# Kernel optimization log

Measured on AMD Instinct MI355X. Metric: run time of the kernel, lower is better.

Reference implementation:

```python
import math
import jax, jax.numpy as jnp
from jax import lax
import numpy as np

D_MODEL = 1024
BATCH = 2
SEQ = 8192
DEPTH = 4
DEC_BATCH = 128
DEC_SEQ = 1
PAST_LEN = 8192

F32 = jnp.float32
A_HEADS = 4
A_QK = 64
A_V = 128
A_WIDTH = A_HEADS * A_V
B_HEADS = 8
B_P = 64
B_WIDTH = B_HEADS * B_P
B_GROUPS = 2
B_STATE = 128
CONV_W = 4
B_CONV_DIM = B_WIDTH + 2 * B_GROUPS * B_STATE
C_HEADS = 8
C_KV = 2
C_HD = 64
C_WIDTH = C_HEADS * C_HD
WINDOW = 128
ROPE_THETA = 10000.0
D_MIX = A_WIDTH + B_WIDTH + C_WIDTH
CHUNK = 64
NORM_EPS = 1e-6
IN_SIZES = (A_HEADS * A_QK, A_HEADS * A_QK, A_WIDTH, A_WIDTH, A_WIDTH, A_HEADS, A_HEADS,
            B_WIDTH, B_CONV_DIM, B_HEADS,
            C_WIDTH, C_KV * C_HD, C_KV * C_HD, C_WIDTH)
D_IN = 2 * A_HEADS * A_QK + 3 * A_WIDTH + 2 * A_HEADS + B_WIDTH + B_CONV_DIM + B_HEADS + 2 * C_WIDTH + 2 * C_KV * C_HD


def _rmsnorm(x, w):
    xf = x.astype(F32)
    y = xf * lax.rsqrt(jnp.mean(xf * xf, axis=-1, keepdims=True) + NORM_EPS)
    return (y * w.astype(F32)).astype(x.dtype)


def _split(x, sizes):
    return jnp.split(x, np.cumsum(sizes)[:-1].tolist(), axis=-1)


def _rope(x, pos):
    half = x.shape[-1] // 2
    inv = ROPE_THETA ** (-jnp.arange(half, dtype=F32) / half)
    ang = pos.astype(F32)[:, None] * inv[None, :]
    cos = jnp.cos(ang)[None, :, None, :]
    sin = jnp.sin(ang)[None, :, None, :]
    xf = x.astype(F32)
    x1, x2 = xf[..., :half], xf[..., half:]
    return jnp.concatenate([x1 * cos - x2 * sin, x2 * cos + x1 * sin], axis=-1).astype(x.dtype)


def _sink_softmax(s, sink):
    sink = sink.astype(F32)
    m = jnp.maximum(jnp.max(s, axis=-1, keepdims=True), sink)
    e = jnp.exp(s - m)
    return e / (jnp.sum(e, axis=-1, keepdims=True) + jnp.exp(sink - m))


def _mlstm(q, k, v, ig, fg, C0, n0, m0):
    N, T, H, DK = q.shape
    DV = v.shape[-1]
    L = math.gcd(T, CHUNK)
    NC = T // L
    q = q.astype(F32).reshape(N, NC, L, H, DK)
    k = (k.astype(F32) * (DK ** -0.5)).reshape(N, NC, L, H, DK)
    v = v.astype(F32).reshape(N, NC, L, H, DV)
    ig = ig.reshape(N, NC, L, H)
    b = jnp.cumsum(jax.nn.log_sigmoid(fg).reshape(N, NC, L, H), axis=2)
    bL = b[:, :, -1]
    g = bL[:, :, None] - b + ig
    m_loc = jnp.max(g, axis=2)
    w = jnp.exp(g - m_loc[:, :, None])
    C_loc = jnp.einsum('nclh,nclhv,nclhk->nchvk', w, v, k)
    n_loc = jnp.einsum('nclh,nclhk->nchk', w, k)

    def step(carry, inp):
        C, n, m = carry
        Cl, nl, ml, bl = inp
        m_new = jnp.maximum(bl + m, ml)
        sp = jnp.exp(bl + m - m_new)
        sl = jnp.exp(ml - m_new)
        C_new = sp[..., None, None] * C + sl[..., None, None] * Cl
        n_new = sp[..., None] * n + sl[..., None] * nl
        return (C_new, n_new, m_new), (C, n, m)

    xs = (jnp.moveaxis(C_loc, 1, 0), jnp.moveaxis(n_loc, 1, 0), jnp.moveaxis(m_loc, 1, 0), jnp.moveaxis(bL, 1, 0))
    (Cf, nf, mf), (Cs, ns, ms) = lax.scan(step, (C0.astype(F32), n0.astype(F32), m0.astype(F32)), xs)
    Cs = jnp.moveaxis(Cs, 0, 1)
    ns = jnp.moveaxis(ns, 0, 1)
    ms = jnp.moveaxis(ms, 0, 1)
    causal = (jnp.arange(L)[:, None] >= jnp.arange(L)[None, :])[:, :, None]
    dmat = jnp.where(causal, b[:, :, :, None] - b[:, :, None] + ig[:, :, None], -jnp.inf)
    inter = b + ms[:, :, None]
    m_t = jnp.maximum(inter, jnp.max(dmat, axis=3))
    s = jnp.exp(dmat - m_t[:, :, :, None]) * jnp.einsum('ncthk,ncshk->nctsh', q, k)
    si = jnp.exp(inter - m_t)
    num = jnp.einsum('nctsh,ncshv->ncthv', s, v) + si[..., None] * jnp.einsum('nchvk,ncthk->ncthv', Cs, q)
    den = jnp.sum(s, axis=3) + si * jnp.einsum('nchk,ncthk->ncth', ns, q)
    h = num / jnp.maximum(jnp.abs(den), jnp.exp(-m_t))[..., None]
    return h.reshape(N, T, H, DV), Cf, nf, mf


def _causal_conv(u, buf, w, b):
    T = u.shape[1]
    full = jnp.concatenate([buf.astype(u.dtype), u], axis=1)
    acc = b
    for j in range(CONV_W):
        acc = acc + full[:, j:j + T] * w[j]
    return jax.nn.silu(acc), full[:, T:]


def _ssd(x, dt, A, Bm, Cm, h0):
    N, T, H, P = x.shape
    G, S = Bm.shape[2], Bm.shape[3]
    E = H // G
    L = math.gcd(T, CHUNK)
    NC = T // L
    x = x.astype(F32).reshape(N, NC, L, G, E, P)
    dt = dt.reshape(N, NC, L, G, E)
    Bm = Bm.astype(F32).reshape(N, NC, L, G, S)
    Cm = Cm.astype(F32).reshape(N, NC, L, G, S)
    a = jnp.cumsum(dt * A.reshape(G, E), axis=2)
    aL = a[:, :, -1]
    h_loc = jnp.einsum('nclge,nclgep,nclgs->ncgeps', jnp.exp(aL[:, :, None] - a) * dt, x, Bm)

    def step(h, inp):
        hl, al = inp
        return jnp.exp(al)[..., None, None] * h + hl, h

    hf, hs = lax.scan(step, h0.astype(F32).reshape(N, G, E, P, S),
                      (jnp.moveaxis(h_loc, 1, 0), jnp.moveaxis(aL, 1, 0)))
    hs = jnp.moveaxis(hs, 0, 1)
    causal = (jnp.arange(L)[:, None] >= jnp.arange(L)[None, :])[:, :, None, None]
    decay = jnp.exp(jnp.where(causal, a[:, :, :, None] - a[:, :, None], -jnp.inf))
    cb = jnp.einsum('nctgs,ncugs->nctug', Cm, Bm)
    wmat = decay * cb[..., None] * dt[:, :, None]
    y = jnp.einsum('nctuge,ncugep->nctgep', wmat, x) + \
        jnp.einsum('nctgs,ncgeps->nctgep', Cm, hs) * jnp.exp(a)[..., None]
    return y.reshape(N, T, H, P), hf.reshape(N, H, P, S)


def _swa_prompt(q, k, v, sinks):
    N, T, HQ, Dh = q.shape
    HK = k.shape[2]
    G = HQ // HK
    Bk = WINDOW
    NB = T // Bk
    q = q.reshape(N, NB, Bk, HK, G, Dh)
    k = k.reshape(N, NB, Bk, HK, Dh)
    v = v.reshape(N, NB, Bk, HK, Dh)
    pad = ((0, 0), (1, 0), (0, 0), (0, 0), (0, 0))
    kk = jnp.concatenate([jnp.pad(k, pad)[:, :-1], k], axis=2)
    vv = jnp.concatenate([jnp.pad(v, pad)[:, :-1], v], axis=2)
    s = jnp.einsum('nbqhgd,nbkhd->nbhgqk', q, kk).astype(F32) * (Dh ** -0.5)
    qpos = jnp.arange(NB)[:, None, None] * Bk + jnp.arange(Bk)[None, :, None]
    kpos = jnp.arange(NB)[:, None, None] * Bk - Bk + jnp.arange(2 * Bk)[None, None, :]
    delta = qpos - kpos
    mask = (delta >= 0) & (delta < WINDOW) & (kpos >= 0)
    s = jnp.where(mask[None, :, None, None], s, -jnp.inf)
    p = _sink_softmax(s, sinks.reshape(HK, G)[:, :, None, None])
    o = jnp.einsum('nbhgqk,nbkhd->nbqhgd', p.astype(vv.dtype), vv)
    return o.reshape(N, T, HQ, Dh)


def _swa_decode(q, k, v, kc, vc, sinks):
    N, T, HQ, Dh = q.shape
    HK = k.shape[2]
    G = HQ // HK
    Wc = kc.shape[1]
    kk = jnp.concatenate([kc.astype(k.dtype), k], axis=1)
    vv = jnp.concatenate([vc.astype(v.dtype), v], axis=1)
    s = jnp.einsum('nqhgd,nkhd->nhgqk', q.reshape(N, T, HK, G, Dh), kk).astype(F32) * (Dh ** -0.5)
    delta = (Wc + jnp.arange(T))[:, None] - jnp.arange(Wc + T)[None, :]
    mask = (delta >= 0) & (delta < WINDOW)
    s = jnp.where(mask, s, -jnp.inf)
    p = _sink_softmax(s, sinks.reshape(HK, G)[:, :, None, None])
    o = jnp.einsum('nhgqk,nkhd->nqhgd', p.astype(vv.dtype), vv).reshape(N, T, HQ, Dh)
    return o, kk[:, -Wc:], vv[:, -Wc:]


def _layer(x, pos, conv_buf, ssm_h, C0, n0, m0, kc, vc,
           norm_w, w_in, a_ib, a_fb, a_nw, conv_w, conv_b, dt_bias, A_log, D_skip, b_nw,
           qn_w, kn_w, sinks, w_out):
    N, T, _ = x.shape
    u = _rmsnorm(x, norm_w) @ w_in
    (aq, ak, av, ao, az, ai, af, bz, bxbc, bdt, cq, ck, cv, cz) = _split(u, IN_SIZES)
    ha, C1, n1, m1 = _mlstm(aq.reshape(N, T, A_HEADS, A_QK), ak.reshape(N, T, A_HEADS, A_QK),
                            av.reshape(N, T, A_HEADS, A_V),
                            ai.astype(F32) + a_ib.astype(F32), af.astype(F32) + a_fb.astype(F32), C0, n0, m0)
    ha = _rmsnorm(ha, a_nw.reshape(A_HEADS, A_V)).reshape(N, T, A_WIDTH)
    ya = (ha * jax.nn.sigmoid(ao.astype(F32)) * jax.nn.silu(az.astype(F32))).astype(x.dtype)
    xbc, conv1 = _causal_conv(bxbc, conv_buf, conv_w, conv_b)
    bx, bB, bC = _split(xbc, (B_WIDTH, B_GROUPS * B_STATE, B_GROUPS * B_STATE))
    dt = jax.nn.softplus(bdt.astype(F32) + dt_bias.astype(F32))
    A = -jnp.exp(A_log.astype(F32))
    bx = bx.reshape(N, T, B_HEADS, B_P)
    yb, h1 = _ssd(bx, dt, A, bB.reshape(N, T, B_GROUPS, B_STATE), bC.reshape(N, T, B_GROUPS, B_STATE), ssm_h)
    yb = yb + D_skip.astype(F32)[:, None] * bx.astype(F32)
    gb = (yb.reshape(N, T, B_WIDTH) * jax.nn.silu(bz.astype(F32))).reshape(N, T, B_GROUPS, B_WIDTH // B_GROUPS)
    yb = _rmsnorm(gb, b_nw.reshape(B_GROUPS, B_WIDTH // B_GROUPS)).reshape(N, T, B_WIDTH).astype(x.dtype)
    q = _rope(_rmsnorm(cq.reshape(N, T, C_HEADS, C_HD), qn_w), pos)
    k = _rope(_rmsnorm(ck.reshape(N, T, C_KV, C_HD), kn_w), pos)
    v = cv.reshape(N, T, C_KV, C_HD)
    if kc is None:
        o = _swa_prompt(q, k, v, sinks)
        k1, v1 = k[:, -WINDOW:], v[:, -WINDOW:]
    else:
        o, k1, v1 = _swa_decode(q, k, v, kc, vc, sinks)
    yc = (o.reshape(N, T, C_WIDTH).astype(F32) * jax.nn.silu(cz.astype(F32))).astype(x.dtype)
    y = jnp.concatenate([ya, yb, yc], axis=-1) @ w_out
    return x + y.astype(x.dtype), (C1, n1, m1, h1, conv1, k1, v1)


def setup_inputs(seed: int = 0) -> dict:
    key = jax.random.key(seed)
    ks = jax.random.split(key, 26)

    def nrm(k, shape, scale):
        return scale * jax.random.normal(k, shape, F32)

    win = min(WINDOW, PAST_LEN)
    dt0 = jnp.exp(jax.random.uniform(ks[16], (DEPTH, B_HEADS), F32, math.log(1e-3), math.log(1e-1)))
    return {
        'x_prompt': nrm(ks[0], (BATCH, SEQ, D_MODEL), 1.0),
# ... rest of the reference not shown
```

## Files before the change

kernel.hip:

```cpp
#include <hip/hip_runtime.h>
#include <hip/hip_cooperative_groups.h>
#include <cstdio>
#include <cstdint>
namespace cg = cooperative_groups;

#ifndef REP_SYNC
#define REP_SYNC 1
#endif
#ifndef REP_P1
#define REP_P1 1
#endif
#ifndef REP_P2
#define REP_P2 1
#endif
#ifndef REP_P3
#define REP_P3 1
#endif
#ifndef REP_P0
#define REP_P0 1
#endif
#ifndef REP_P4
#define REP_P4 1
#endif
#ifndef RT_SAMPLE
// ... 474 lines not shown
    u32x4 raw[11];
#pragma unroll
    for (int r = 0; r < 11; ++r) {
        const int t2 = tt0 + r - 3;
        const u32x4 v = *(const u32x4*)(u + (size_t)(seq0 + (t2 >= 0 ? t2 : 0)) * NIN + C_BX + ch);
        const unsigned msk = t2 >= 0 ? 0xffffffffu : 0u;
        raw[r] = (u32x4){v[0] & msk, v[1] & msk, v[2] & msk, v[3] & msk};
    }
#pragma unroll
    for (int r = 0; r < 11; ++r) {
        float x[8]; unpack8(raw[r], x);
#pragma unroll
        for (int jj = 0; jj < 4; ++jj) {
            const int t = r - jj;
            if (t >= 0 && t < 8) {
#pragma unroll
                for (int j = 0; j < 8; ++j) o[t][j] += x[j] * w[jj][j];
            }
        }
    }
#pragma unroll
    for (int t = 0; t < 8; ++t)
#pragma unroll
        for (int j = 0; j < 8; ++j) o[t][j] = siluf_(o[t][j]);
}

__device__ __forceinline__ void mlstm_local(lptr lds, const Ctx& X, int l, int task, int tid) {
    const int h = task & 3, c = (task >> 2) & 127, n = task >> 9;
    const int lane = tid & 63, wave = tid >> 6, fr = lane & 15, fq = lane >> 4;
    const int row0 = n * SEQ + c * 64, nh = n * 4 + h;
    lptr VwT = lds;
    lptr KT = lds + 18432;
    LAS float* wv = (LAS float*)(lds + 27648);
    u32x4 vraw[2], kraw;
#pragma unroll
    for (int it = 0; it < 2; ++it) { const int p = tid + it * NT, tok = p >> 4, v8 = (p & 15) * 8; vraw[it] = *(const u32x4*)(XU + (size_t)(row0 + tok) * NIN + C_AV + h * 128 + v8); }
    { const int tok = tid >> 3, k8 = (tid & 7) * 8; kraw = *(const u32x4*)(XU + (size_t)(row0 + tok) * NIN + C_AK + h * 64 + k8); }
    if (wave == 0) {
        const bf16_t* ur = XU + (size_t)(row0 + lane) * NIN;
        const float fg = bf2f(ur[C_AF + h]) + XPAR(P_AFB)[l * 4 + h], ig = bf2f(ur[C_AI + h]) + XPAR(P_AIB)[l * 4 + h];
        const float b = wave_scan_sum(logsigf_(fg), lane);
        const float bl = __shfl(b, 63);
        const float g = bl - b + ig;
        const float ml = wave_max(g);
        wv[lane] = __expf(g - ml);
        if (lane == 0) { XML[nh * 128 + c] = ml; XBL[nh * 128 + c] = bl; }
    }
    __syncthreads();
#pragma unroll
    for (int it = 0; it < 2; ++it) {
        const int p = tid + it * NT, tok = p >> 4, v8 = (p & 15) * 8;
        float x[8]; unpack8(vraw[it], x);
        const float w = wv[tok];
#pragma unroll
        for (int j = 0; j < 8; ++j) *(LAS bf16_t*)(VwT + (((v8 + j) * 72 + tok) << 1)) = (bf16_t)f2bf(x[j] * w);
    }
    {
        const int tok = tid >> 3, k8 = (tid & 7) * 8;
        float x[8]; unpack8(kraw, x);
#pragma unroll
        for (int j = 0; j < 8; ++j) *(LAS bf16_t*)(KT + (((k8 + j) * 72 + tok) << 1)) = (bf16_t)f2bf(x[j] * 0.125f);
    }
    __syncthreads();
    {
        bf16_t* dst = (bf16_t*)XMC + ((size_t)nh * 128 + c) * 8192;
        bf16x8 b0 = lds_frag(VwT, 16 * wave + fr, fq * 8, 72), b1 = lds_frag(VwT, 16 * wave + fr, 32 + fq * 8, 72);
#pragma unroll
        for (int mt = 0; mt < 4; ++mt) {
            f32x4 acc = {0.f, 0.f, 0.f, 0.f};
            acc = mfma16(lds_frag(KT, 16 * mt + fr, fq * 8, 72), b0, acc);
            acc = mfma16(lds_frag(KT, 16 * mt + fr, 32 + fq * 8, 72), b1, acc);
            { u32x2 w; w[0] = pk2(acc[0], acc[1]); w[1] = pk2(acc[2], acc[3]); *(u32x2*)(dst + (16 * wave + fr) * 64 + 16 * mt + 4 * fq) = w; }
        }
    }
    if (tid < 64) {
        float s = 0.f;
#pragma unroll 8
        for (int t = 0; t < 64; ++t) s += bf2f(*(const LAS bf16_t*)(KT + ((tid * 72 + t) << 1))) * wv[t];
        XMN[((size_t)nh * 128 + c) * 64 + tid] = s;
    }
    __syncthreads();
}

__device__ __forceinline__ void ssd_local(lptr lds, const Ctx& X, int l, int task, int tid) {
    const int g = task & 1, c = (task >> 1) & 127, n = task >> 8;
    const int lane = tid & 63, wave = tid >> 6, fr = lane & 15, fq = lane >> 4;
    const int seq0 = n * SEQ, row0 = seq0 + c * 64;
    lptr XwT = lds;
    lptr BT = lds + 36864;
    LAS float* wl = (LAS float*)(lds + 55296);
    {
        const float* cw = XPAR(P_CW) + l * 4096; const float* cb = XPAR(P_CB) + l * 1024;
        const int cg = lane;
        float o[8][8];
        {
            const int cgc = cg < 48 ? cg : 47;
            const int ch = cgc < 32 ? g * 256 + cgc * 8 : 512 + g * 128 + (cgc - 32) * 8;
            conv8x8(XU, seq0, c * 64 + 8 * wave, ch, cw, cb, o);
        }
    if (wave < 4) {
        const int hh = 4 * g + wave;
        const float dt = softplusf_(bf2f(XU[(size_t)(row0 + lane) * NIN + C_BDT + hh]) + XPAR(P_DTB)[l * 8 + hh]);
        const float A = -__expf(XPAR(P_ALOG)[l * 8 + hh]);
        const float a = wave_scan_sum(dt * A, lane);
        const float aL = __shfl(a, 63);
        wl[wave * 64 + lane] = __expf(aL - a) * dt;
        if (lane == 0) XSA[(n * 8 + hh) * 128 + c] = aL;
    }
    __syncthreads();
        if (cg < 48) {
            if (cg < 32) {
                float wt[8];
#pragma unroll
                for (int t = 0; t < 8; ++t) wt[t] = wl[(cg >> 3) * 64 + 8 * wave + t];
#pragma unroll
                for (int jx = 0; jx < 8; ++jx) {
                    float v[8];
#pragma unroll
                    for (int t = 0; t < 8; ++t) v[t] = o[t][jx] * wt[t];
                    *(LAS u32x4*)(XwT + (((cg * 8 + jx) * 72 + 8 * wave) << 1)) = pack8(v);
                }
            } else {
#pragma unroll
                for (int jx = 0; jx < 8; ++jx) {
                    float v[8];
#pragma unroll
                    for (int t = 0; t < 8; ++t) v[t] = o[t][jx];
                    *(LAS u32x4*)(BT + ((((cg - 32) * 8 + jx) * 72 + 8 * wave) << 1)) = pack8(v);
                }
            }
        }
    }
    __syncthreads();
    {
        const int hl = wave >> 1, ph = wave & 1, hh = 4 * g + hl;
        bf16_t* dst = (bf16_t*)XSH + ((size_t)(n * 8 + hh) * 128 + c) * 8192;
        bf16x8 bx[2][2];
#pragma unroll
        for (int ntl = 0; ntl < 2; ++ntl)
#pragma unroll
            for (int kk = 0; kk < 2; ++kk) bx[ntl][kk] = lds_frag(XwT, hl * 64 + ph * 32 + ntl * 16 + fr, kk * 32 + fq * 8, 72);
#pragma unroll
        for (int mt = 0; mt < 8; ++mt) {
            bf16x8 a0 = lds_frag(BT, 16 * mt + fr, fq * 8, 72), a1 = lds_frag(BT, 16 * mt + fr, 32 + fq * 8, 72);
#pragma unroll
            for (int ntl = 0; ntl < 2; ++ntl) {
                f32x4 acc = {0.f, 0.f, 0.f, 0.f};
                acc = mfma16(a0, bx[ntl][0], acc); acc = mfma16(a1, bx[ntl][1], acc);
                { u32x2 w; w[0] = pk2(acc[0], acc[1]); w[1] = pk2(acc[2], acc[3]); *(u32x2*)(dst + (ph * 32 + ntl * 16 + fr) * 128 + 16 * mt + 4 * fq) = w; }
            }
        }
    }
    __syncthreads();
}

__device__ __forceinline__ void swa_prompt(lptr lds, const Ctx& X, int l, int task, int tid) {
    const int kvh = task & 1, qb = (task >> 1) & 63, n = task >> 7;
    const int lane = tid & 63, wave = tid >> 6, fr = lane & 15, fq = lane >> 4;
    const int seq0 = n * SEQ;
    lptr Kn = lds;
    lptr Vt = lds + 36864;
    lptr Pw = lds + 70656 + wave * 8448;
    const float* knw = XPAR(P_KNW) + l * 64; const float* qnw = XPAR(P_QNW) + l * 64;
#pragma unroll
    for (int it = 0; it < 2; ++it) {
        const int item = tid + it * NT, j = item >> 2, qd = item & 3, t = qb * 128 - 128 + j;
        float o1[8], o2[8];
        {
            const int tc = t >= 0 ? t : 0;
            const bf16_t* kr = XU + (size_t)(seq0 + tc) * NIN + C_CK + kvh * 64;
            float x1[8], x2[8]; unpack8(*(const u32x4*)(kr + qd * 8), x1); unpack8(*(const u32x4*)(kr + 32 + qd * 8), x2);
            float ss = 0.f;
#pragma unroll
            for (int jj = 0; jj < 8; ++jj) ss += x1[jj] * x1[jj] + x2[jj] * x2[jj];
            ss += __shfl_xor(ss, 1); ss += __shfl_xor(ss, 2);
            const float rs = rsqrtf(ss * (1.f / 64.f) + EPS);
            const f32x4* cs = (const f32x4*)(XROPE + ((size_t)tc * 32 + qd * 8) * 2);
            f32x4 csv[4];
#pragma unroll
            for (int q4 = 0; q4 < 4; ++q4) csv[q4] = cs[q4];
            const float zm = t >= 0 ? 1.f : 0.f;
#pragma unroll
            for (int jj = 0; jj < 8; ++jj) {
                const float a = x1[jj] * rs * knw[qd * 8 + jj], b = x2[jj] * rs * knw[32 + qd * 8 + jj], co = csv[jj >> 1][(jj & 1) * 2], si = csv[jj >> 1][(jj & 1) * 2 + 1];
                o1[jj] = (a * co - b * si) * zm; o2[jj] = (b * co + a * si) * zm;
            }
        }
        *(LAS u32x4*)(Kn + ((j * 72 + qd * 8) << 1)) = pack8(o1);
        *(LAS u32x4*)(Kn + ((j * 72 + 32 + qd * 8) << 1)) = pack8(o2);
        if (qb == 63 && j >= 128) {
            float* ko = X.out + O_PK + ((((size_t)l * 2 + n) * 128 + (j - 128)) * 2 + kvh) * 64;
            *(f32x4*)(ko + qd * 8) = (f32x4){o1[0], o1[1], o1[2], o1[3]}; *(f32x4*)(ko + qd * 8 + 4) = (f32x4){o1[4], o1[5], o1[6], o1[7]};
            *(f32x4*)(ko + 32 + qd * 8) = (f32x4){o2[0], o2[1], o2[2], o2[3]}; *(f32x4*)(ko + 32 + qd * 8 + 4) = (f32x4){o2[4], o2[5], o2[6], o2[7]};
        }
    }
#pragma unroll
    for (int it = 0; it < 4; ++it) {
        const int item = tid + it * NT, j = item >> 3, d8 = (item & 7) * 8, t = qb * 128 - 128 + j;
        u32x4 w = *(const u32x4*)(XU + (size_t)(seq0 + (t >= 0 ? t : 0)) * NIN + C_CV + kvh * 64 + d8);
        { const unsigned msk = t >= 0 ? 0xffffffffu : 0u; w = (u32x4){w[0] & msk, w[1] & msk, w[2] & msk, w[3] & msk}; }
#pragma unroll
        for (int jj = 0; jj < 8; ++jj) *(LAS bf16_t*)(Vt + (((d8 + jj) * 264 + j) << 1)) = (bf16_t)((w[jj >> 1] >> ((jj & 1) * 16)) & 0xffffu);
        if (qb == 63 && j >= 128) {
            float x[8]; unpack8(w, x);
            float* vo = X.out + O_PV + ((((size_t)l * 2 + n) * 128 + (j - 128)) * 2 + kvh) * 64 + d8;
            *(f32x4*)(vo) = (f32x4){x[0], x[1], x[2], x[3]}; *(f32x4*)(vo + 4) = (f32x4){x[4], x[5], x[6], x[7]};
        }
    }
    __syncthreads();
    const int hq = kvh * 4 + (wave >> 1), i0 = (wave & 1) * 64;
    const float sink = XPAR(P_SINK)[l * 8 + hq];
    float qw1[8], qw2[8];
#pragma unroll
    for (int jj = 0; jj < 8; ++jj) { qw1[jj] = qnw[fq * 8 + jj]; qw2[jj] = qnw[32 + fq * 8 + jj]; }
    u32x4 qn0, qn1; f32x4 csn[4];
    {
        const int t = qb * 128 + i0 + fr;
        const bf16_t* qr = XU + (size_t)(seq0 + t) * NIN + C_CQ + hq * 64;
        qn0 = *(const u32x4*)(qr + fq * 8); qn1 = *(const u32x4*)(qr + 32 + fq * 8);
        const f32x4* cs = (const f32x4*)(XROPE + ((size_t)t * 32 + fq * 8) * 2);
#pragma unroll
        for (int q4 = 0; q4 < 4; ++q4) csn[q4] = cs[q4];
    }
#pragma unroll 1
    for (int mt = 0; mt < 4; ++mt) {
        const int q0 = i0 + mt * 16;
        const u32x4 q0r = qn0, q1r = qn1; f32x4 csc[4];
#pragma unroll
        for (int q4 = 0; q4 < 4; ++q4) csc[q4] = csn[q4];
        unsigned short czv[4][4];
#pragma unroll
        for (int ii = 0; ii < 4; ++ii)
#pragma unroll
            for (int ntl = 0; ntl < 4; ++ntl) czv[ntl][ii] = XU[((size_t)seq0 + qb * 128 + q0 + fq * 4 + ii) * NIN + C_CZ + hq * 64 + 16 * ntl + fr];
        {
            const int mn = mt < 3 ? mt + 1 : 3;
            const int t = qb * 128 + i0 + mn * 16 + fr;
            const bf16_t* qr = XU + (size_t)(seq0 + t) * NIN + C_CQ + hq * 64;
            qn0 = *(const u32x4*)(qr + fq * 8); qn1 = *(const u32x4*)(qr + 32 + fq * 8);
// ... 226 lines not shown
                s0 += kf[j] * qs[(kvh * 4 + 0) * 64 + d8 * 8 + j]; s1 += kf[j] * qs[(kvh * 4 + 1) * 64 + d8 * 8 + j];
                s2 += kf[j] * qs[(kvh * 4 + 2) * 64 + d8 * 8 + j]; s3 += kf[j] * qs[(kvh * 4 + 3) * 64 + d8 * 8 + j];
            }
        }
        sc[(kvh * 4 + 0) * 128 + jj] = s0; sc[(kvh * 4 + 1) * 128 + jj] = s1; sc[(kvh * 4 + 2) * 128 + jj] = s2; sc[(kvh * 4 + 3) * 128 + jj] = s3;
    }
    __syncthreads();
    {
        const int hq = wave; const float s0 = sc[hq * 128 + lane], s1 = sc[hq * 128 + 64 + lane], sink = XPAR(P_SINK)[l * 8 + hq];
        const float m = fmaxf(wave_max(fmaxf(s0, s1)), sink);
        const float e0 = __expf(s0 - m), e1 = __expf(s1 - m);
        const float inv = 1.f / (wave_sum(e0 + e1) + __expf(sink - m));
        sc[hq * 128 + lane] = e0 * inv; sc[hq * 128 + 64 + lane] = e1 * inv;
    }
    __syncthreads();
    {
        const int hq = tid >> 6, d = tid & 63, kvh = hq >> 2;
        float o = 0.f;
#pragma unroll 16
        for (int jj = 0; jj < 128; ++jj) o += sc[hq * 128 + jj] * bf2f(*(const LAS bf16_t*)(Vl + ((jj * 136 + kvh * 64 + d) << 1)));
        XMIX[row * DMIX + 1024 + tid] = (bf16_t)f2bf(o * siluf_(uf[C_CZ + tid]));
    }
    }
    __syncthreads();
}

__device__ __forceinline__ void scans(const Ctx& X, int l, int gt, int nthreads) {
    for (int item = gt; item < 98816; item += nthreads) {
        if (item < 32768) {
            const int nh = item >> 12, e = (item & 4095) * 2;
            const bf16_t* base = (const bf16_t*)XMC + (size_t)nh * 128 * 8192 + e;
            const float* ml = XML + nh * 128; const float* bl = XBL + nh * 128;
            float m = 0.f; f32x2 st = {0.f, 0.f};
            for (int c0 = 0; c0 < 128; c0 += 8) {
                f32x2 cl[8];
#pragma unroll
                for (int j = 0; j < 8; ++j) { const unsigned w = *(const unsigned*)(base + (size_t)(c0 + j) * 8192); cl[j] = (f32x2){__uint_as_float(w << 16), __uint_as_float(w & 0xffff0000u)}; }
#pragma unroll
                for (int j = 0; j < 8; ++j) {
                    const float mlj = ml[c0 + j], blj = bl[c0 + j], mn = fmaxf(blj + m, mlj), sp = __expf(blj + m - mn), sl = __expf(mlj - mn);
                    *(unsigned*)(XCSB + ((size_t)nh * 128 + c0 + j) * 8192 + e) = pk2(st[0], st[1]);
                    if (e == 0) XMS[nh * 128 + c0 + j] = m;
                    st = st * sp + cl[j] * sl; m = mn;
                }
            }
            *(f32x2*)(X.out + O_PC + ((size_t)l * 8 + nh) * 8192 + e) = st;
            if (e == 0) X.out[O_PM + l * 8 + nh] = m;
        } else if (item < 98304) {
            const int i1 = item - 32768, nhh = i1 >> 12, e = (i1 & 4095) * 2;
            const bf16_t* base = (const bf16_t*)XSH + (size_t)nhh * 128 * 8192 + e;
            const float* al = XSA + nhh * 128;
            f32x2 st = {0.f, 0.f};
            for (int c0 = 0; c0 < 128; c0 += 8) {
                f32x2 cl[8];
#pragma unroll
                for (int j = 0; j < 8; ++j) { const unsigned w = *(const unsigned*)(base + (size_t)(c0 + j) * 8192); cl[j] = (f32x2){__uint_as_float(w << 16), __uint_as_float(w & 0xffff0000u)}; }
#pragma unroll
                for (int j = 0; j < 8; ++j) {
                    const float dec = __expf(al[c0 + j]);
                    *(unsigned*)(XHSB + ((size_t)nhh * 128 + c0 + j) * 8192 + e) = pk2(st[0], st[1]);
                    st = st * dec + cl[j];
                }
            }
            *(f32x2*)(X.out + O_PH + ((size_t)l * 16 + nhh) * 8192 + e) = st;
        } else {
            const int i2 = item - 98304, nh = i2 >> 6, k = i2 & 63;
            float* base = XMN + (size_t)nh * 128 * 64 + k;
            const float* ml = XML + nh * 128; const float* bl = XBL + nh * 128;
            float m = 0.f, st = 0.f;
            for (int c = 0; c < 128; ++c) {
                const float mlj = ml[c], blj = bl[c], mn = fmaxf(blj + m, mlj), sp = __expf(blj + m - mn), sl = __expf(mlj - mn);
                const float cl = base[c * 64];
                XNS[(size_t)nh * 128 * 64 + c * 64 + k] = st;
                st = st * sp + cl * sl; m = mn;
            }
            X.out[O_PN + ((size_t)l * 8 + nh) * 64 + k] = st;
        }
    }
}

__device__ __forceinline__ void mlstm_out(lptr lds, const Ctx& X, int l, int task, int tid) {
    const int h = task & 3, c = (task >> 2) & 127, n = task >> 9;
    const int lane = tid & 63, wave = tid >> 6, fr = lane & 15, fq = lane >> 4;
    const int row0 = n * SEQ + c * 64, nh = n * 4 + h;
    lptr Qs = lds;
    lptr Ks = lds + 9216;
    lptr Vt = lds + 18432;
    lptr Sb = lds + 36864 + wave * 2304;
    LAS float* bv = (LAS float*)(lds + 55296);
    LAS float* dv = bv + 64;
    LAS float* mtv = bv + 128;
    LAS float* siv = bv + 192;
    LAS float* qnv = bv + 256;
    LAS float* ssqp = bv + 384;
    LAS float* nsv = bv + 512;
    const int mti = wave >> 1, half = wave & 1;
    u32x4 csf[2][4];
    {
        const bf16_t* Cs = XCSB + ((size_t)nh * 128 + c) * 8192;
#pragma unroll
        for (int kk = 0; kk < 2; ++kk)
#pragma unroll
            for (int ntl = 0; ntl < 4; ++ntl) csf[kk][ntl] = *(const u32x4*)(Cs + (64 * half + 16 * ntl + fr) * 64 + kk * 32 + fq * 8);
    }
    unsigned short aov[4][4], azv[4][4]; float anw[4];
#pragma unroll
    for (int ntl = 0; ntl < 4; ++ntl) {
        const int v = h * 128 + 64 * half + 16 * ntl + fr;
        anw[ntl] = XPAR(P_ANW)[l * 512 + v];
#pragma unroll
        for (int ii = 0; ii < 4; ++ii) {
            const size_t row = (size_t)row0 + 16 * mti + fq * 4 + ii;
            aov[ntl][ii] = XU[row * NIN + C_AO + v]; azv[ntl][ii] = XU[row * NIN + C_AZ + v];
        }
    }
    u32x4 qraw, kraw, vraw[2];
    {
        const int tok = tid >> 3, k8 = (tid & 7) * 8;
        const bf16_t* ur = XU + (size_t)(row0 + tok) * NIN;
        qraw = *(const u32x4*)(ur + C_AQ + h * 64 + k8); kraw = *(const u32x4*)(ur + C_AK + h * 64 + k8);
#pragma unroll
        for (int it = 0; it < 2; ++it) { const int p = tid + it * NT, tk = p >> 4, v8 = (p & 15) * 8; vraw[it] = *(const u32x4*)(XU + (size_t)(row0 + tk) * NIN + C_AV + h * 128 + v8); }
    }
    if (wave == 0) {
        const bf16_t* ur = XU + (size_t)(row0 + lane) * NIN;
        const float fg = bf2f(ur[C_AF + h]) + XPAR(P_AFB)[l * 4 + h], ig = bf2f(ur[C_AI + h]) + XPAR(P_AIB)[l * 4 + h];
        const float b = wave_scan_sum(logsigf_(fg), lane);
        const float dd = ig - b;
        const float cm = wave_scan_max(dd, lane);
        const float ms = XMS[nh * 128 + c];
        const float mt = b + fmaxf(ms, cm);
        bv[lane] = b; dv[lane] = dd; mtv[lane] = mt; siv[lane] = __expf(b + ms - mt);
        nsv[lane] = XNS[((size_t)nh * 128 + c) * 64 + lane];
    }
    {
        const int tok = tid >> 3, k8 = (tid & 7) * 8;
        *(LAS u32x4*)(Qs + ((tok * 72 + k8) << 1)) = qraw;
        float x[8]; unpack8(kraw, x);
#pragma unroll
        for (int j = 0; j < 8; ++j) x[j] *= 0.125f;
        *(LAS u32x4*)(Ks + ((tok * 72 + k8) << 1)) = pack8(x);
    }
#pragma unroll
    for (int it = 0; it < 2; ++it) {
        const int p = tid + it * NT, tok = p >> 4, v8 = (p & 15) * 8;
        const u32x4 w = vraw[it];
#pragma unroll
        for (int j = 0; j < 8; ++j) *(LAS bf16_t*)(Vt + (((v8 + j) * 72 + tok) << 1)) = (bf16_t)((w[j >> 1] >> ((j & 1) * 16)) & 0xffffu);
    }
    __syncthreads();
    bf16x8 qa[2];
    qa[0] = lds_frag(Qs, 16 * mti + fr, fq * 8, 72); qa[1] = lds_frag(Qs, 16 * mti + fr, 32 + fq * 8, 72);
    {
        float x0[8], x1[8]; unpack8(__builtin_bit_cast(u32x4, qa[0]), x0); unpack8(__builtin_bit_cast(u32x4, qa[1]), x1);
        float d = 0.f;
#pragma unroll
        for (int j = 0; j < 8; ++j) d += x0[j] * nsv[fq * 8 + j] + x1[j] * nsv[32 + fq * 8 + j];
        d += __shfl_xor(d, 16); d += __shfl_xor(d, 32);
        if (fq == 0) qnv[wave * 16 + fr] = d;
    }
    float rsum[4] = {0.f, 0.f, 0.f, 0.f};
#pragma unroll
    for (int ntl = 0; ntl < 4; ++ntl) {
        f32x4 s = {0.f, 0.f, 0.f, 0.f};
        s = mfma16(qa[0], lds_frag(Ks, 16 * ntl + fr, fq * 8, 72), s);
        s = mfma16(qa[1], lds_frag(Ks, 16 * ntl + fr, 32 + fq * 8, 72), s);
#pragma unroll
        for (int ii = 0; ii < 4; ++ii) {
            const int t = 16 * mti + fq * 4 + ii, sidx = 16 * ntl + fr;
            const float wgt = (sidx <= t) ? __expf(bv[t] + dv[sidx] - mtv[t]) : 0.f;
            const float sv = wgt * s[ii];
            rsum[ii] += sv;
            *(LAS bf16_t*)(Sb + (((fq * 4 + ii) * 72 + sidx) << 1)) = (bf16_t)f2bf(sv);
        }
    }
    LDS_FENCE();
    f32x4 acc[4];
#pragma unroll
    for (int ntl = 0; ntl < 4; ++ntl) acc[ntl] = (f32x4){0.f, 0.f, 0.f, 0.f};
#pragma unroll
    for (int kk = 0; kk < 2; ++kk) {
// ... 40 lines not shown
    }
    __syncthreads();
}

__device__ __forceinline__ void ssd_out(lptr lds, const Ctx& X, int l, int task, int tid) {
    const int g = task & 1, c = (task >> 1) & 127, n = task >> 8;
    const int lane = tid & 63, wave = tid >> 6, fr = lane & 15, fq = lane >> 4;
    const int seq0 = n * SEQ, row0 = seq0 + c * 64;
    lptr Cm = lds;
    lptr Bm = lds + 17408;
    lptr Xt = lds + 34816;
    LAS float* CBf = (LAS float*)(lds + 71680);
    LAS float* av = (LAS float*)(lds + 89088);
    LAS float* dtv = (LAS float*)(lds + 90112);
    LAS float* ssq = (LAS float*)(lds + 91136);
    const int hl = wave >> 1, th = wave & 1, hh = 4 * g + hl;
    u32x4 hsf[4][4];
    {
        const bf16_t* hs = XHSB + ((size_t)(n * 8 + hh) * 128 + c) * 8192;
#pragma unroll
        for (int kk = 0; kk < 4; ++kk)
#pragma unroll
            for (int ntl = 0; ntl < 4; ++ntl) hsf[kk][ntl] = *(const u32x4*)(hs + (16 * ntl + fr) * 128 + kk * 32 + fq * 8);
    }
    if (wave < 4) {
        const int hh = 4 * g + wave;
        const float dt = softplusf_(bf2f(XU[(size_t)(row0 + lane) * NIN + C_BDT + hh]) + XPAR(P_DTB)[l * 8 + hh]);
        const float A = -__expf(XPAR(P_ALOG)[l * 8 + hh]);
        av[wave * 64 + lane] = wave_scan_sum(dt * A, lane);
        dtv[wave * 64 + lane] = dt;
    }
    {
        const float* cw = XPAR(P_CW) + l * 4096; const float* cb = XPAR(P_CB) + l * 1024;
        const int cg = lane;
        const int ch = cg < 32 ? g * 256 + cg * 8 : (cg < 48 ? 512 + g * 128 + (cg - 32) * 8 : 768 + g * 128 + (cg - 48) * 8);
        float o[8][8];
        conv8x8(XU, seq0, c * 64 + 8 * wave, ch, cw, cb, o);
        if (cg < 32) {
#pragma unroll
            for (int jx = 0; jx < 8; ++jx) {
                float v[8];
#pragma unroll
                for (int t = 0; t < 8; ++t) v[t] = o[t][jx];
                *(LAS u32x4*)(Xt + (((cg * 8 + jx) * 72 + 8 * wave) << 1)) = pack8(v);
            }
        } else {
            lptr dstm = cg < 48 ? Bm : Cm; const int s8 = (cg < 48 ? cg - 32 : cg - 48) * 8;
#pragma unroll
            for (int t = 0; t < 8; ++t) *(LAS u32x4*)(dstm + (((8 * wave + t) * 136 + s8) << 1)) = pack8(o[t]);
        }
    }
    __syncthreads();
    unsigned short bzv[2][4][4]; float bnw[4];
#pragma unroll
    for (int ntl = 0; ntl < 4; ++ntl) {
        bnw[ntl] = XPAR(P_BNW)[l * 512 + hh * 64 + 16 * ntl + fr];
#pragma unroll
        for (int mi = 0; mi < 2; ++mi)
#pragma unroll
            for (int ii = 0; ii < 4; ++ii) bzv[mi][ntl][ii] = XU[((size_t)row0 + 16 * (2 * th + mi) + fq * 4 + ii) * NIN + C_BZ + hh * 64 + 16 * ntl + fr];
    }
    {
        const int mt = wave >> 1;
#pragma unroll
        for (int q = 0; q < 2; ++q) {
            const int ntl = 2 * (wave & 1) + q;
            f32x4 acc = {0.f, 0.f, 0.f, 0.f};
#pragma unroll
            for (int kk = 0; kk < 4; ++kk) acc = mfma16(lds_frag(Cm, 16 * mt + fr, kk * 32 + fq * 8, 136), lds_frag(Bm, 16 * ntl + fr, kk * 32 + fq * 8, 136), acc);
#pragma unroll
            for (int ii = 0; ii < 4; ++ii) CBf[(16 * mt + fq * 4 + ii) * 68 + 16 * ntl + fr] = acc[ii];
        }
    }
    __syncthreads();
    f32x4 y1[2][4], y2[2][4];
#pragma unroll
    for (int mi = 0; mi < 2; ++mi)
#pragma unroll
        for (int ntl = 0; ntl < 4; ++ntl) { y1[mi][ntl] = (f32x4){0.f, 0.f, 0.f, 0.f}; y2[mi][ntl] = (f32x4){0.f, 0.f, 0.f, 0.f}; }
#pragma unroll
    for (int kk = 0; kk < 2; ++kk) {
        bf16x8 bx[4];
// ... 165 lines not shown
            for (int t = bid; t < 512; t += G) for (int _q = 0; _q < RT_SLOC; ++_q) ssd_local(lds, X, l, t, OPQ(tid));
            for (int t = bid; t < 1024; t += G) for (int _q = 0; _q < RT_MLOC; ++_q) mlstm_local(lds, X, l, t, OPQ(tid));
            if (bid == G - 1) {
                for (int i = tid; i < 2 * 3 * 1024; i += NT) {
                    const int ch = i & 1023, j = (i >> 10) % 3, n = i / 3072;
                    X.out[O_PCONV + (((size_t)l * 2 + n) * 3 + j) * 1024 + ch] = bf2f(XU[(size_t)(n * SEQ + SEQ - 3 + j) * NIN + C_BX + ch]);
                }
            }
        }
        SEAM(pb + 1);
        if (IN(pb + 2)) {
            if (bid >= G - 4) {
                pg8::Gemm g{XMIX, XWOUT + (size_t)l * D * DMIX, MPAD, D, DMIX}; pg8::SampleOrder S{G - 4, 4, bid};
                if (l == 0) { pg8::EpiRes_<1, 0> E{X.xp, X.xs, X.out, XXB, XSSQ}; pg8::gemm_phase<pg8::EpiRes_<1, 0>, pg8::SampleOrder, true>(lds, g, S, E, OPQ(tid)); }
                else if (l < 3) { pg8::EpiRes_<1, 1> E{X.xp, X.xs, X.out, XXB, XSSQ}; pg8::gemm_phase<pg8::EpiRes_<1, 1>, pg8::SampleOrder, true>(lds, g, S, E, OPQ(tid)); }
                else { pg8::EpiRes_<1, 2> E{X.xp, X.xs, X.out, XXB, XSSQ}; pg8::gemm_phase<pg8::EpiRes_<1, 2>, pg8::SampleOrder, true>(lds, g, S, E, OPQ(tid)); }
            }
            for (int _r = 0; _r < REP_P3; ++_r) scans(X, l, bid * NT + OPQ(tid), G * NT);
        }
        SEAM(pb + 2);
        if (IN(pb + 3)) for (int _r = 0; _r < REP_P4; ++_r) {
            for (int task = bid; task < 1536; task += G) {
                if (task < 512) for (int _q = 0; _q < RT_SOUT; ++_q) ssd_out(lds, X, l, task, OPQ(tid));
                else mlstm_out(lds, X, l, task - 512, OPQ(tid));
            }
        }
        SEAM(pb + 3);
        if (IN(pb + 4)) {
            {
                pg8::Gemm g{XMIX, XWOUT + (size_t)l * D * DMIX, MPAD, D, DMIX}; pg8::StaticOrder S; S.init(TP, D, G, bid);
#ifdef PROBE_P5
                { pg8::EpiProbe EP{(const unsigned*)(X.ws + 64), XSSQ}; pg8::gemm_phase<pg8::EpiProbe, pg8::StaticOrder, false, GEMM_SP2>(lds, g, S, EP, OPQ(tid)); }
#endif
                if (l == 0) { pg8::EpiRes_<2, 0> E{X.xp, X.xs, X.out, XXB, XSSQ}; pg8::gemm_phase<pg8::EpiRes_<2, 0>, pg8::StaticOrder, false, GEMM_SP2>(lds, g, S, E, OPQ(tid)); }
                else if (l < 3) { pg8::EpiRes_<2, 1> E{X.xp, X.xs, X.out, XXB, XSSQ}; pg8::gemm_phase<pg8::EpiRes_<2, 1>, pg8::StaticOrder, false, GEMM_SP2>(lds, g, S, E, OPQ(tid)); }
                else { pg8::EpiRes_<2, 2> E{X.xp, X.xs, X.out, XXB, XSSQ}; pg8::gemm_phase<pg8::EpiRes_<2, 2>, pg8::StaticOrder, false, GEMM_SP2>(lds, g, S, E, OPQ(tid)); }
            }
            if (l < 3 && bid < 20) {
                pg8::Gemm g{XXB, XWIN + (size_t)(l + 1) * NIN * D, MPAD, NIN, D}; pg8::SampleOrder S{0, 20, bid};
                pg8::EpiUh E{XU, XSSQ};
                pg8::gemm_phase<pg8::EpiUh, pg8::SampleOrder, true>(lds, g, S, E, OPQ(tid));
            }
        }
        SEAM(pb + 4);
    }
#undef IN
#undef SEAM
}

extern "C" void kernel_launch(void* const* d_in, const int* in_sizes, int n_in, void* d_out, int out_size, void* d_ws, size_t ws_size, hipStream_t stream) {
    static int grid_blocks = 0;
    if (!grid_blocks) {
        int dev = 0, cus = 0, per_cu = 0;
        hipGetDevice(&dev);
        hipDeviceGetAttribute(&cus, hipDeviceAttributeMultiprocessorCount, dev);
        hipOccupancyMaxActiveBlocksPerMultiprocessor(&per_cu, mega, NT, 0);
        if (per_cu < 1) { fprintf(stderr, "occupancy query returned %d\n", per_cu); per_cu = 1; }
        grid_blocks = cus * 1;
        if (ws_size < WS_END) fprintf(stderr, "workspace too small: %zu < %zu\n", ws_size, (size_t)WS_END);
    }
    (void)hipMemsetAsync(d_ws, 0, 16384, stream);
    Args a{};
    for (int i = 0; i < 24; ++i) a.in[i] = (const float*)d_in[i];
    a.out = (float*)d_out; a.ws = (unsigned char*)d_ws;
    const int NPH = 21;
#if MULTI_LAUNCH
    for (int p = 0; p < NPH; ++p) {
        a.ph_lo = p; a.ph_hi = p + 1;
        void* kargs[] = {&a};
// ... 11 lines not shown
```

Before: 2.249 ms.

## Vectorize transposed LDS stores in mLSTM, SSD, and attention chunk loaders

Reworks the thread-to-data mapping in several chunk-local routines so each lane loads an 8-token by 8-channel block and writes packed 128-bit transposed rows into LDS, replacing per-element 16-bit scattered LDS stores. It also vectorizes the normaliser reduction reads, deepens the chunk-scan load batching from 8 to 16, and passes a new alignment template argument to the output-projection GEMM. The aim is fewer LDS store instructions and bank conflicts in the transposes. In exchange, fewer waves take part in loading, and the larger register arrays may raise register pressure.

```diff
diff --git a/kernel.hip b/kernel.hip
--- a/kernel.hip
+++ b/kernel.hip
@@ -530,10 +530,13 @@
     lptr VwT = lds;
     lptr KT = lds + 18432;
     LAS float* wv = (LAS float*)(lds + 27648);
-    u32x4 vraw[2], kraw;
-#pragma unroll
-    for (int it = 0; it < 2; ++it) { const int p = tid + it * NT, tok = p >> 4, v8 = (p & 15) * 8; vraw[it] = *(const u32x4*)(XU + (size_t)(row0 + tok) * NIN + C_AV + h * 128 + v8); }
-    { const int tok = tid >> 3, k8 = (tid & 7) * 8; kraw = *(const u32x4*)(XU + (size_t)(row0 + tok) * NIN + C_AK + h * 64 + k8); }
+    const int tg = lane & 7, cgq = lane >> 3;
+    u32x4 blk[8];
+    if (wave >= 1 && wave <= 3) {
+        const int col = wave < 3 ? C_AV + h * 128 + ((wave - 1) * 8 + cgq) * 8 : C_AK + h * 64 + cgq * 8;
+#pragma unroll
+        for (int t = 0; t < 8; ++t) blk[t] = *(const u32x4*)(XU + (size_t)(row0 + 8 * tg + t) * NIN + col);
+    }
     if (wave == 0) {
         const bf16_t* ur = XU + (size_t)(row0 + lane) * NIN;
         const float fg = bf2f(ur[C_AF + h]) + XPAR(P_AFB)[l * 4 + h], ig = bf2f(ur[C_AI + h]) + XPAR(P_AIB)[l * 4 + h];
@@ -545,19 +548,20 @@
         if (lane == 0) { XML[nh * 128 + c] = ml; XBL[nh * 128 + c] = bl; }
     }
     __syncthreads();
-#pragma unroll
-    for (int it = 0; it < 2; ++it) {
-        const int p = tid + it * NT, tok = p >> 4, v8 = (p & 15) * 8;
-        float x[8]; unpack8(vraw[it], x);
-        const float w = wv[tok];
-#pragma unroll
-        for (int j = 0; j < 8; ++j) *(LAS bf16_t*)(VwT + (((v8 + j) * 72 + tok) << 1)) = (bf16_t)f2bf(x[j] * w);
-    }
-    {
-        const int tok = tid >> 3, k8 = (tid & 7) * 8;
-        float x[8]; unpack8(kraw, x);
-#pragma unroll
-        for (int j = 0; j < 8; ++j) *(LAS bf16_t*)(KT + (((k8 + j) * 72 + tok) << 1)) = (bf16_t)f2bf(x[j] * 0.125f);
+    if (wave >= 1 && wave <= 3) {
+        float xs[8][8];
+#pragma unroll
+        for (int t = 0; t < 8; ++t) { unpack8(blk[t], xs[t]); const float w = wave < 3 ? wv[8 * tg + t] : 0.125f;
+#pragma unroll
+            for (int j = 0; j < 8; ++j) xs[t][j] *= w; }
+        lptr dstT = wave < 3 ? VwT + ((((wave - 1) * 8 + cgq) * 8 * 72) << 1) : KT + ((cgq * 8 * 72) << 1);
+#pragma unroll
+        for (int j = 0; j < 8; ++j) {
+            float v[8];
+#pragma unroll
+            for (int t = 0; t < 8; ++t) v[t] = xs[t][j];
+            *(LAS u32x4*)(dstT + ((j * 72 + 8 * tg) << 1)) = pack8(v);
+        }
     }
     __syncthreads();
     {
@@ -573,8 +577,12 @@
     }
     if (tid < 64) {
         float s = 0.f;
-#pragma unroll 8
-        for (int t = 0; t < 64; ++t) s += bf2f(*(const LAS bf16_t*)(KT + ((tid * 72 + t) << 1))) * wv[t];
+#pragma unroll
+        for (int t8 = 0; t8 < 8; ++t8) {
+            float kf[8]; unpack8(*(const LAS u32x4*)(KT + ((tid * 72 + t8 * 8) << 1)), kf);
+#pragma unroll
+            for (int jx = 0; jx < 8; ++jx) s += kf[jx] * wv[t8 * 8 + jx];
+        }
         XMN[((size_t)nh * 128 + c) * 64 + tid] = s;
     }
     __syncthreads();
@@ -589,43 +597,40 @@
     LAS float* wl = (LAS float*)(lds + 55296);
     {
         const float* cw = XPAR(P_CW) + l * 4096; const float* cb = XPAR(P_CB) + l * 1024;
-        const int cg = lane;
+        const int tg = lane & 7, cg = wave * 8 + (lane >> 3);
         float o[8][8];
-        {
-            const int cgc = cg < 48 ? cg : 47;
-            const int ch = cgc < 32 ? g * 256 + cgc * 8 : 512 + g * 128 + (cgc - 32) * 8;
-            conv8x8(XU, seq0, c * 64 + 8 * wave, ch, cw, cb, o);
-        }
-    if (wave < 4) {
-        const int hh = 4 * g + wave;
-        const float dt = softplusf_(bf2f(XU[(size_t)(row0 + lane) * NIN + C_BDT + hh]) + XPAR(P_DTB)[l * 8 + hh]);
-        const float A = -__expf(XPAR(P_ALOG)[l * 8 + hh]);
-        const float a = wave_scan_sum(dt * A, lane);
-        const float aL = __shfl(a, 63);
-        wl[wave * 64 + lane] = __expf(aL - a) * dt;
-        if (lane == 0) XSA[(n * 8 + hh) * 128 + c] = aL;
-    }
-    __syncthreads();
-        if (cg < 48) {
-            if (cg < 32) {
-                float wt[8];
-#pragma unroll
-                for (int t = 0; t < 8; ++t) wt[t] = wl[(cg >> 3) * 64 + 8 * wave + t];
-#pragma unroll
-                for (int jx = 0; jx < 8; ++jx) {
-                    float v[8];
-#pragma unroll
-                    for (int t = 0; t < 8; ++t) v[t] = o[t][jx] * wt[t];
-                    *(LAS u32x4*)(XwT + (((cg * 8 + jx) * 72 + 8 * wave) << 1)) = pack8(v);
-                }
-            } else {
-#pragma unroll
-                for (int jx = 0; jx < 8; ++jx) {
-                    float v[8];
-#pragma unroll
-                    for (int t = 0; t < 8; ++t) v[t] = o[t][jx];
-                    *(LAS u32x4*)(BT + ((((cg - 32) * 8 + jx) * 72 + 8 * wave) << 1)) = pack8(v);
-                }
+        if (wave < 6) {
+            const int ch = cg < 32 ? g * 256 + cg * 8 : 512 + g * 128 + (cg - 32) * 8;
+            conv8x8(XU, seq0, c * 64 + 8 * tg, ch, cw, cb, o);
+        }
+        if (wave < 4) {
+            const int hh = 4 * g + wave;
+            const float dt = softplusf_(bf2f(XU[(size_t)(row0 + lane) * NIN + C_BDT + hh]) + XPAR(P_DTB)[l * 8 + hh]);
+            const float A = -__expf(XPAR(P_ALOG)[l * 8 + hh]);
+            const float a = wave_scan_sum(dt * A, lane);
+            const float aL = __shfl(a, 63);
+            wl[wave * 64 + lane] = __expf(aL - a) * dt;
+            if (lane == 0) XSA[(n * 8 + hh) * 128 + c] = aL;
+        }
+        __syncthreads();
+        if (wave < 4) {
+            float wt[8];
+#pragma unroll
+            for (int t = 0; t < 8; ++t) wt[t] = wl[wave * 64 + 8 * tg + t];
+#pragma unroll
+            for (int jx = 0; jx < 8; ++jx) {
+                float v[8];
+#pragma unroll
+                for (int t = 0; t < 8; ++t) v[t] = o[t][jx] * wt[t];
+                *(LAS u32x4*)(XwT + (((cg * 8 + jx) * 72 + 8 * tg) << 1)) = pack8(v);
+            }
+        } else if (wave < 6) {
+#pragma unroll
+            for (int jx = 0; jx < 8; ++jx) {
+                float v[8];
+#pragma unroll
+                for (int t = 0; t < 8; ++t) v[t] = o[t][jx];
+                *(LAS u32x4*)(BT + ((((cg - 32) * 8 + jx) * 72 + 8 * tg) << 1)) = pack8(v);
             }
         }
     }
@@ -692,17 +697,33 @@
             *(f32x4*)(ko + 32 + qd * 8) = (f32x4){o2[0], o2[1], o2[2], o2[3]}; *(f32x4*)(ko + 32 + qd * 8 + 4) = (f32x4){o2[4], o2[5], o2[6], o2[7]};
         }
     }
-#pragma unroll
-    for (int it = 0; it < 4; ++it) {
-        const int item = tid + it * NT, j = item >> 3, d8 = (item & 7) * 8, t = qb * 128 - 128 + j;
-        u32x4 w = *(const u32x4*)(XU + (size_t)(seq0 + (t >= 0 ? t : 0)) * NIN + C_CV + kvh * 64 + d8);
-        { const unsigned msk = t >= 0 ? 0xffffffffu : 0u; w = (u32x4){w[0] & msk, w[1] & msk, w[2] & msk, w[3] & msk}; }
-#pragma unroll
-        for (int jj = 0; jj < 8; ++jj) *(LAS bf16_t*)(Vt + (((d8 + jj) * 264 + j) << 1)) = (bf16_t)((w[jj >> 1] >> ((jj & 1) * 16)) & 0xffffu);
-        if (qb == 63 && j >= 128) {
-            float x[8]; unpack8(w, x);
-            float* vo = X.out + O_PV + ((((size_t)l * 2 + n) * 128 + (j - 128)) * 2 + kvh) * 64 + d8;
-            *(f32x4*)(vo) = (f32x4){x[0], x[1], x[2], x[3]}; *(f32x4*)(vo + 4) = (f32x4){x[4], x[5], x[6], x[7]};
+    if (wave < 4) {
+        const int tg = tid & 31, cg = tid >> 5;
+        u32x4 vb[8];
+#pragma unroll
+        for (int t8 = 0; t8 < 8; ++t8) {
+            const int jk = 8 * tg + t8, t = qb * 128 - 128 + jk;
+            u32x4 w = *(const u32x4*)(XU + (size_t)(seq0 + (t >= 0 ? t : 0)) * NIN + C_CV + kvh * 64 + cg * 8);
+            const unsigned msk = t >= 0 ? 0xffffffffu : 0u;
+            vb[t8] = (u32x4){w[0] & msk, w[1] & msk, w[2] & msk, w[3] & msk};
+        }
+#pragma unroll
+        for (int jj = 0; jj < 8; ++jj) {
+            u32x4 w;
+#pragma unroll
+            for (int tp = 0; tp < 4; ++tp) {
+                const unsigned lo = (vb[2 * tp][jj >> 1] >> ((jj & 1) * 16)) & 0xffffu, hi = (vb[2 * tp + 1][jj >> 1] >> ((jj & 1) * 16)) & 0xffffu;
+                w[tp] = lo | (hi << 16);
+            }
+            *(LAS u32x4*)(Vt + (((cg * 8 + jj) * 264 + 8 * tg) << 1)) = w;
+        }
+        if (qb == 63 && tg >= 16) {
+#pragma unroll
+            for (int t8 = 0; t8 < 8; ++t8) {
+                float x[8]; unpack8(vb[t8], x);
+                float* vo = X.out + O_PV + ((((size_t)l * 2 + n) * 128 + (8 * tg + t8 - 128)) * 2 + kvh) * 64 + cg * 8;
+                *(f32x4*)(vo) = (f32x4){x[0], x[1], x[2], x[3]}; *(f32x4*)(vo + 4) = (f32x4){x[4], x[5], x[6], x[7]};
+            }
         }
     }
     __syncthreads();
@@ -995,12 +1016,12 @@
             const bf16_t* base = (const bf16_t*)XMC + (size_t)nh * 128 * 8192 + e;
             const float* ml = XML + nh * 128; const float* bl = XBL + nh * 128;
             float m = 0.f; f32x2 st = {0.f, 0.f};
-            for (int c0 = 0; c0 < 128; c0 += 8) {
-                f32x2 cl[8];
-#pragma unroll
-                for (int j = 0; j < 8; ++j) { const unsigned w = *(const unsigned*)(base + (size_t)(c0 + j) * 8192); cl[j] = (f32x2){__uint_as_float(w << 16), __uint_as_float(w & 0xffff0000u)}; }
-#pragma unroll
-                for (int j = 0; j < 8; ++j) {
+            for (int c0 = 0; c0 < 128; c0 += 16) {
+                f32x2 cl[16];
+#pragma unroll
+                for (int j = 0; j < 16; ++j) { const unsigned w = *(const unsigned*)(base + (size_t)(c0 + j) * 8192); cl[j] = (f32x2){__uint_as_float(w << 16), __uint_as_float(w & 0xffff0000u)}; }
+#pragma unroll
+                for (int j = 0; j < 16; ++j) {
                     const float mlj = ml[c0 + j], blj = bl[c0 + j], mn = fmaxf(blj + m, mlj), sp = __expf(blj + m - mn), sl = __expf(mlj - mn);
                     *(unsigned*)(XCSB + ((size_t)nh * 128 + c0 + j) * 8192 + e) = pk2(st[0], st[1]);
                     if (e == 0) XMS[nh * 128 + c0 + j] = m;
@@ -1014,12 +1035,12 @@
             const bf16_t* base = (const bf16_t*)XSH + (size_t)nhh * 128 * 8192 + e;
             const float* al = XSA + nhh * 128;
             f32x2 st = {0.f, 0.f};
-            for (int c0 = 0; c0 < 128; c0 += 8) {
-                f32x2 cl[8];
-#pragma unroll
-                for (int j = 0; j < 8; ++j) { const unsigned w = *(const unsigned*)(base + (size_t)(c0 + j) * 8192); cl[j] = (f32x2){__uint_as_float(w << 16), __uint_as_float(w & 0xffff0000u)}; }
-#pragma unroll
-                for (int j = 0; j < 8; ++j) {
+            for (int c0 = 0; c0 < 128; c0 += 16) {
+                f32x2 cl[16];
+#pragma unroll
+                for (int j = 0; j < 16; ++j) { const unsigned w = *(const unsigned*)(base + (size_t)(c0 + j) * 8192); cl[j] = (f32x2){__uint_as_float(w << 16), __uint_as_float(w & 0xffff0000u)}; }
+#pragma unroll
+                for (int j = 0; j < 16; ++j) {
                     const float dec = __expf(al[c0 + j]);
                     *(unsigned*)(XHSB + ((size_t)nhh * 128 + c0 + j) * 8192 + e) = pk2(st[0], st[1]);
                     st = st * dec + cl[j];
@@ -1077,13 +1098,16 @@
             aov[ntl][ii] = XU[row * NIN + C_AO + v]; azv[ntl][ii] = XU[row * NIN + C_AZ + v];
         }
     }
-    u32x4 qraw, kraw, vraw[2];
+    u32x4 qraw, kraw, vblk[8];
+    const int tgv = lane & 7, cgv = (wave & 1) * 8 + (lane >> 3);
     {
         const int tok = tid >> 3, k8 = (tid & 7) * 8;
         const bf16_t* ur = XU + (size_t)(row0 + tok) * NIN;
         qraw = *(const u32x4*)(ur + C_AQ + h * 64 + k8); kraw = *(const u32x4*)(ur + C_AK + h * 64 + k8);
-#pragma unroll
-        for (int it = 0; it < 2; ++it) { const int p = tid + it * NT, tk = p >> 4, v8 = (p & 15) * 8; vraw[it] = *(const u32x4*)(XU + (size_t)(row0 + tk) * NIN + C_AV + h * 128 + v8); }
+        if (wave == 2 || wave == 3) {
+#pragma unroll
+            for (int t = 0; t < 8; ++t) vblk[t] = *(const u32x4*)(XU + (size_t)(row0 + 8 * tgv + t) * NIN + C_AV + h * 128 + cgv * 8);
+        }
     }
     if (wave == 0) {
         const bf16_t* ur = XU + (size_t)(row0 + lane) * NIN;
@@ -1104,12 +1128,17 @@
         for (int j = 0; j < 8; ++j) x[j] *= 0.125f;
         *(LAS u32x4*)(Ks + ((tok * 72 + k8) << 1)) = pack8(x);
     }
-#pragma unroll
-    for (int it = 0; it < 2; ++it) {
-        const int p = tid + it * NT, tok = p >> 4, v8 = (p & 15) * 8;
-        const u32x4 w = vraw[it];
-#pragma unroll
-        for (int j = 0; j < 8; ++j) *(LAS bf16_t*)(Vt + (((v8 + j) * 72 + tok) << 1)) = (bf16_t)((w[j >> 1] >> ((j & 1) * 16)) & 0xffffu);
+    if (wave == 2 || wave == 3) {
+#pragma unroll
+        for (int j = 0; j < 8; ++j) {
+            u32x4 w;
+#pragma unroll
+            for (int tp = 0; tp < 4; ++tp) {
+                const unsigned lo = (vblk[2 * tp][j >> 1] >> ((j & 1) * 16)) & 0xffffu, hi = (vblk[2 * tp + 1][j >> 1] >> ((j & 1) * 16)) & 0xffffu;
+                w[tp] = lo | (hi << 16);
+            }
+            *(LAS u32x4*)(Vt + (((cgv * 8 + j) * 72 + 8 * tgv) << 1)) = w;
+        }
     }
     __syncthreads();
     bf16x8 qa[2];
@@ -1216,22 +1245,23 @@
     }
     {
         const float* cw = XPAR(P_CW) + l * 4096; const float* cb = XPAR(P_CB) + l * 1024;
-        const int cg = lane;
-        const int ch = cg < 32 ? g * 256 + cg * 8 : (cg < 48 ? 512 + g * 128 + (cg - 32) * 8 : 768 + g * 128 + (cg - 48) * 8);
         float o[8][8];
-        conv8x8(XU, seq0, c * 64 + 8 * wave, ch, cw, cb, o);
-        if (cg < 32) {
+        if (wave < 4) {
+            const int tg = lane & 7, cg = wave * 8 + (lane >> 3);
+            conv8x8(XU, seq0, c * 64 + 8 * tg, g * 256 + cg * 8, cw, cb, o);
 #pragma unroll
             for (int jx = 0; jx < 8; ++jx) {
                 float v[8];
 #pragma unroll
                 for (int t = 0; t < 8; ++t) v[t] = o[t][jx];
-                *(LAS u32x4*)(Xt + (((cg * 8 + jx) * 72 + 8 * wave) << 1)) = pack8(v);
+                *(LAS u32x4*)(Xt + (((cg * 8 + jx) * 72 + 8 * tg) << 1)) = pack8(v);
             }
         } else {
-            lptr dstm = cg < 48 ? Bm : Cm; const int s8 = (cg < 48 ? cg - 32 : cg - 48) * 8;
-#pragma unroll
-            for (int t = 0; t < 8; ++t) *(LAS u32x4*)(dstm + (((8 * wave + t) * 136 + s8) << 1)) = pack8(o[t]);
+            const int tg = lane >> 3, s8 = ((wave & 1) * 8 + (lane & 7)) * 8;
+            conv8x8(XU, seq0, c * 64 + 8 * tg, (wave < 6 ? 512 : 768) + g * 128 + s8, cw, cb, o);
+            lptr dstm = wave < 6 ? Bm : Cm;
+#pragma unroll
+            for (int t = 0; t < 8; ++t) *(LAS u32x4*)(dstm + (((8 * tg + t) * 136 + s8) << 1)) = pack8(o[t]);
         }
     }
     __syncthreads();
@@ -1463,9 +1493,9 @@
 #ifdef PROBE_P5
                 { pg8::EpiProbe EP{(const unsigned*)(X.ws + 64), XSSQ}; pg8::gemm_phase<pg8::EpiProbe, pg8::StaticOrder, false, GEMM_SP2>(lds, g, S, EP, OPQ(tid)); }
 #endif
-                if (l == 0) { pg8::EpiRes_<2, 0> E{X.xp, X.xs, X.out, XXB, XSSQ}; pg8::gemm_phase<pg8::EpiRes_<2, 0>, pg8::StaticOrder, false, GEMM_SP2>(lds, g, S, E, OPQ(tid)); }
-                else if (l < 3) { pg8::EpiRes_<2, 1> E{X.xp, X.xs, X.out, XXB, XSSQ}; pg8::gemm_phase<pg8::EpiRes_<2, 1>, pg8::StaticOrder, false, GEMM_SP2>(lds, g, S, E, OPQ(tid)); }
-                else { pg8::EpiRes_<2, 2> E{X.xp, X.xs, X.out, XXB, XSSQ}; pg8::gemm_phase<pg8::EpiRes_<2, 2>, pg8::StaticOrder, false, GEMM_SP2>(lds, g, S, E, OPQ(tid)); }
+                if (l == 0) { pg8::EpiRes_<2, 0> E{X.xp, X.xs, X.out, XXB, XSSQ}; pg8::gemm_phase<pg8::EpiRes_<2, 0>, pg8::StaticOrder, false, GEMM_SP2, GEMM_ALIGN>(lds, g, S, E, OPQ(tid)); }
+                else if (l < 3) { pg8::EpiRes_<2, 1> E{X.xp, X.xs, X.out, XXB, XSSQ}; pg8::gemm_phase<pg8::EpiRes_<2, 1>, pg8::StaticOrder, false, GEMM_SP2, GEMM_ALIGN>(lds, g, S, E, OPQ(tid)); }
+                else { pg8::EpiRes_<2, 2> E{X.xp, X.xs, X.out, XXB, XSSQ}; pg8::gemm_phase<pg8::EpiRes_<2, 2>, pg8::StaticOrder, false, GEMM_SP2, GEMM_ALIGN>(lds, g, S, E, OPQ(tid)); }
             }
             if (l < 3 && bid < 20) {
                 pg8::Gemm g{XXB, XWIN + (size_t)(l + 1) * NIN * D, MPAD, NIN, D}; pg8::SampleOrder S{0, 20, bid};
```

Measured after the change: 2.186 ms. -2.8%, faster.
